# Kernel optimization log

Measured on AMD Instinct MI355X. Metric: run time of the kernel, lower is better.

The kernel has to match this reference:

```python
"""Hybrid bidirectional encoder trunk: DEPTH pre-norm residual layers, each with a
Griffin-style gated parallel token-mixing sub-layer (four mixers on one shared
RMS-normalised input) followed by a squared-ReLU MLP, then a final RMSNorm.

Token mixers (each 4 heads, 256 of the 1024 mixing channels):
  A: global grouped-query attention, per-head RMS-normed q/k, 2-D axial rotary
     (row = t // GRID_W on the first half of each head, column = t % GRID_W on the
     second half), swept in 128-query blocks.
  B: 2-D neighbourhood attention over the token grid, min(8, ROWS) x 16 clamped
     window, keys/values gathered per 128-query row-block, learned per-head
     2-D relative-offset bias.
  C: windowed grouped-query attention (|t - s| <= 128) with ALiBi distance
     penalty and a learned per-head sink logit, in banded 128-blocks.
  D: multi-head latent attention (low-rank q and kv compression, decoupled
     shared rotary key), swept in 128-query blocks.
Input  x: (BATCH, SEQ, D_MODEL) float32.  Output: (BATCH, SEQ, D_MODEL).
"""
import jax, jax.numpy as jnp
from jax import lax
import numpy as np

D_MODEL = 1024
BATCH = 2
SEQ = 16384
DEPTH = 2

GRID_W = 64
HEAD_DIM = 64
QB = 128
N_BRANCH = 4
BRANCH_W = 256
A_HEADS = 4
A_KV_HEADS = 2
B_HEADS = 4
NA_ROWS = 8
NA_COLS = 16
C_HEADS = 4
C_KV_HEADS = 2
WINDOW = 128
D_HEADS = 4
MLA_Q_RANK = 192
MLA_KV_RANK = 128
MLA_NOPE = 64
MLA_ROPE = 32
MLA_V = 64
D_FF = 4 * D_MODEL
ROPE_THETA = 10000.0
EPS = 1e-6

IN_SPLITS = (
    A_HEADS * HEAD_DIM, A_KV_HEADS * HEAD_DIM, A_KV_HEADS * HEAD_DIM,
    B_HEADS * HEAD_DIM, B_HEADS * HEAD_DIM, B_HEADS * HEAD_DIM,
    C_HEADS * HEAD_DIM, C_KV_HEADS * HEAD_DIM, C_KV_HEADS * HEAD_DIM,
    MLA_Q_RANK, MLA_KV_RANK, MLA_ROPE,
)
IN_W = sum(IN_SPLITS)


def rms_norm(x, g):
    x32 = x.astype(jnp.float32)
    y = x32 * lax.rsqrt(jnp.mean(x32 * x32, axis=-1, keepdims=True) + EPS)
    return y.astype(x.dtype) * g


def rope(x, pos):
    """Rotate-half rotary on the last dim of x (B, S, ..., d) with positions pos (S,)."""
    d = x.shape[-1]
    half = d // 2
    inv = jnp.power(ROPE_THETA, -jnp.arange(half, dtype=jnp.float32) / half)
    ang = pos.astype(jnp.float32)[:, None] * inv
    ang = ang.reshape((ang.shape[0],) + (1,) * (x.ndim - 3) + (half,))
    c, s = jnp.cos(ang).astype(x.dtype), jnp.sin(ang).astype(x.dtype)
    x1, x2 = x[..., :half], x[..., half:]
    return jnp.concatenate([x1 * c - x2 * s, x2 * c + x1 * s], axis=-1)


def axial_rope(x, row, col):
    half = x.shape[-1] // 2
    return jnp.concatenate([rope(x[..., :half], row), rope(x[..., half:], col)], axis=-1)


def global_attention(q, k, v, scale):
    """q (B,S,Hk,G,dq), k (B,S,Hk,dq), v (B,S,Hk,dv) -> (B,S,Hk*G*dv), 128-query blocks."""
    B, S, Hk, G, dq = q.shape
    nb = S // QB
    qb = q.reshape(B, nb, QB, Hk, G, dq).transpose(1, 0, 2, 3, 4, 5)

    def one(qblk):
        s = jnp.einsum('bqkgd,bskd->bkgqs', qblk, k).astype(jnp.float32) * scale
        p = jax.nn.softmax(s, axis=-1).astype(v.dtype)
        return jnp.einsum('bkgqs,bskd->bqkgd', p, v)

    o = lax.map(one, qb)
    return o.transpose(1, 0, 2, 3, 4, 5).reshape(B, S, Hk * G * v.shape[-1])


def neighbourhood_attention(q, k, v, rel_bias):
    """q,k,v (B,S,H,hd); rel_bias (H, 2*NA_ROWS-1, 2*NA_COLS-1) -> (B,S,H*hd)."""
    B, S, H, hd = q.shape
    rows = S // GRID_W
    wr, wc = min(NA_ROWS, rows), NA_COLS
    nk = wr * wc
    t = jnp.arange(S, dtype=jnp.int32)
    r, c = t // GRID_W, t % GRID_W
    rs = jnp.clip(r - wr // 2, 0, rows - wr)
    cs = jnp.clip(c - wc // 2, 0, GRID_W - wc)
    kr = rs[:, None] + jnp.arange(wr, dtype=jnp.int32)
    kc = cs[:, None] + jnp.arange(wc, dtype=jnp.int32)
    idx = (kr[:, :, None] * GRID_W + kc[:, None, :]).reshape(S, nk)
    dr = kr - r[:, None] + (NA_ROWS - 1)
    dc = kc - c[:, None] + (NA_COLS - 1)
    bidx = (dr[:, :, None] * (2 * NA_COLS - 1) + dc[:, None, :]).reshape(S, nk)
    table = rel_bias.reshape(H, -1).astype(jnp.float32)
    nb = S // QB
    qb = q.reshape(B, nb, QB, H, hd).transpose(1, 0, 2, 3, 4)
    scale = hd ** -0.5

    def one(args):
        qblk, ib, bb = args
        kg, vg = k[:, ib], v[:, ib]
        s = jnp.einsum('bqhd,bqkhd->bhqk', qblk, kg).astype(jnp.float32) * scale
        s = s + table[:, bb][None]
        p = jax.nn.softmax(s, axis=-1).astype(v.dtype)
        return jnp.einsum('bhqk,bqkhd->bqhd', p, vg)

    o = lax.map(one, (qb, idx.reshape(nb, QB, nk), bidx.reshape(nb, QB, nk)))
    return o.transpose(1, 0, 2, 3, 4).reshape(B, S, H * hd)


def window_sink_attention(q, k, v, sink):
    """q (B,S,Hk,G,hd), k/v (B,S,Hk,hd), sink (Hk*G,) -> (B,S,Hk*G*hd)."""
    B, S, Hk, G, hd = q.shape
    nb = S // QB
    qb = q.reshape(B, nb, QB, Hk, G, hd)

    def bands(a):
        ap = jnp.pad(a, ((0, 0), (QB, QB), (0, 0), (0, 0))).reshape(B, nb + 2, QB, Hk, a.shape[-1])
        return jnp.concatenate([ap[:, :-2], ap[:, 1:-1], ap[:, 2:]], axis=2)

    kb, vb = bands(k), bands(v)
    s = jnp.einsum('bnqkgd,bnskd->bnkgqs', qb, kb).astype(jnp.float32) * (hd ** -0.5)
    i = jnp.arange(QB, dtype=jnp.int32)
    l = jnp.arange(3 * QB, dtype=jnp.int32)
    diff = i[:, None] - l[None, :] + QB
    kpos = (jnp.arange(nb, dtype=jnp.int32)[:, None] - 1) * QB + l[None, :]
    mask = (jnp.abs(diff) <= WINDOW)[None] & ((kpos >= 0) & (kpos < S))[:, None, :]
    slopes = jnp.exp2(-8.0 * jnp.arange(1, Hk * G + 1, dtype=jnp.float32) / (Hk * G))
    alibi = -slopes.reshape(Hk, G)[:, :, None, None] * jnp.abs(diff).astype(jnp.float32)
    s = jnp.where(mask[None, :, None, None], s + alibi, -jnp.inf)
    sk = jnp.broadcast_to(sink.reshape(Hk, G)[:, :, None, None].astype(jnp.float32), s.shape[:-1] + (1,))
    p = jax.nn.softmax(jnp.concatenate([s, sk], axis=-1), axis=-1)[..., :-1].astype(v.dtype)
    o = jnp.einsum('bnkgqs,bnskd->bnqkgd', p, vb)
    return o.reshape(B, S, Hk * G * hd)


def setup_inputs(seed: int = 0) -> dict:
    key = jax.random.key(seed)
    ks = jax.random.split(key, 24)

    def nrm(k, shape, scale):
        return jax.random.normal(k, shape, jnp.float32) * scale

    D = D_MODEL
    return {
        "x": nrm(ks[0], (BATCH, SEQ, D), 1.0),
        "norm1_g": 1.0 + nrm(ks[1], (DEPTH, D), 0.05),
        "w_in": nrm(ks[2], (DEPTH, D, IN_W), D ** -0.5),
        "w_gate": nrm(ks[3], (DEPTH, D, N_BRANCH * D), D ** -0.5),
        "b_gate": nrm(ks[4], (DEPTH, N_BRANCH * D), 0.1),
        "a_q_norm_g": 1.0 + nrm(ks[5], (DEPTH, HEAD_DIM), 0.05),
        "a_k_norm_g": 1.0 + nrm(ks[6], (DEPTH, HEAD_DIM), 0.05),
        "b_rel_bias": nrm(ks[7], (DEPTH, B_HEADS, 2 * NA_ROWS - 1, 2 * NA_COLS - 1), 0.5),
        "c_sink": nrm(ks[8], (DEPTH, C_HEADS), 0.5),
        "d_q_norm_g": 1.0 + nrm(ks[9], (DEPTH, MLA_Q_RANK), 0.05),
        "d_kv_norm_g": 1.0 + nrm(ks[10], (DEPTH, MLA_KV_RANK), 0.05),
        "d_w_uq": nrm(ks[11], (DEPTH, MLA_Q_RANK, D_HEADS * (MLA_NOPE + MLA_ROPE)), MLA_Q_RANK ** -0.5),
        "d_w_ukv": nrm(ks[12], (DEPTH, MLA_KV_RANK, D_HEADS * (MLA_NOPE + MLA_V)), MLA_KV_RANK ** -0.5),
        "w_branch": nrm(ks[13], (DEPTH, N_BRANCH, BRANCH_W, D), BRANCH_W ** -0.5),
        "w_o": nrm(ks[14], (DEPTH, D, D), D ** -0.5),
        "norm2_g": 1.0 + nrm(ks[15], (DEPTH, D), 0.05),
        "w_ff1": nrm(ks[16], (DEPTH, D, D_FF), D ** -0.5),
        "w_ff2": nrm(ks[17], (DEPTH, D_FF, D), D_FF ** -0.5),
        "final_g": 1.0 + nrm(ks[18], (D,), 0.05),
    }


def reference(x, norm1_g, w_in, w_gate, b_gate, a_q_norm_g, a_k_norm_g, b_rel_bias,
              c_sink, d_q_norm_g, d_kv_norm_g, d_w_uq, d_w_ukv, w_branch, w_o,
              norm2_g, w_ff1, w_ff2, final_g):
    B, S, D = x.shape
    t = jnp.arange(S, dtype=jnp.int32)
    row, col = t // GRID_W, t % GRID_W
    cuts = np.cumsum(IN_SPLITS)[:-1].tolist()
    for l in range(DEPTH):
        h = rms_norm(x, norm1_g[l])
        (aq, ak, av, bq, bk, bv, cq, ck, cv,
         c_q, c_kv, k_rope) = jnp.split(h @ w_in[l], cuts, axis=-1)

        aq = rms_norm(aq.reshape(B, S, A_HEADS, HEAD_DIM), a_q_norm_g[l])
        ak = rms_norm(ak.reshape(B, S, A_KV_HEADS, HEAD_DIM), a_k_norm_g[l])
        aq = axial_rope(aq.reshape(B, S, A_KV_HEADS, A_HEADS // A_KV_HEADS, HEAD_DIM), row, col)
        ak = axial_rope(ak, row, col)
        o_a = global_attention(aq, ak, av.reshape(B, S, A_KV_HEADS, HEAD_DIM), HEAD_DIM ** -0.5)

        o_b = neighbourhood_attention(bq.reshape(B, S, B_HEADS, HEAD_DIM),
                                      bk.reshape(B, S, B_HEADS, HEAD_DIM),
                                      bv.reshape(B, S, B_HEADS, HEAD_DIM), b_rel_bias[l])

        o_c = window_sink_attention(cq.reshape(B, S, C_KV_HEADS, C_HEADS // C_KV_HEADS, HEAD_DIM),
                                    ck.reshape(B, S, C_KV_HEADS, HEAD_DIM),
                                    cv.reshape(B, S, C_KV_HEADS, HEAD_DIM), c_sink[l])

        qd = (rms_norm(c_q, d_q_norm_g[l]) @ d_w_uq[l]).reshape(B, S, D_HEADS, MLA_NOPE + MLA_ROPE)
        q_nope, q_rot = qd[..., :MLA_NOPE], rope(qd[..., MLA_NOPE:], t)
        kvd = (rms_norm(c_kv, d_kv_norm_g[l]) @ d_w_ukv[l]).reshape(B, S, D_HEADS, MLA_NOPE + MLA_V)
        k_nope, vd = kvd[..., :MLA_NOPE], kvd[..., MLA_NOPE:]
        k_rot = jnp.broadcast_to(rope(k_rope[:, :, None, :], t), (B, S, D_HEADS, MLA_ROPE))
        qd = jnp.concatenate([q_nope, q_rot], axis=-1)[:, :, :, None, :]
        kd = jnp.concatenate([k_nope, k_rot], axis=-1)
        o_d = global_attention(qd, kd, vd, (MLA_NOPE + MLA_ROPE) ** -0.5)

        br = jnp.stack([o_a, o_b, o_c, o_d], axis=2)
        y = jnp.einsum('bsnc,ncd->bsnd', br, w_branch[l])
        g = jax.nn.sigmoid(h @ w_gate[l] + b_gate[l]).reshape(B, S, N_BRANCH, D)
        x = x + jnp.sum(g * y, axis=2) @ w_o[l]

        h2 = rms_norm(x, norm2_g[l])
        x = x + jnp.square(jax.nn.relu(h2 @ w_ff1[l])) @ w_ff2[l]
    return rms_norm(x, final_g)
```

## Files before the change

kernel.hip:

```cpp
#include <hip/hip_runtime.h>
#include <hip/hip_cooperative_groups.h>
#include <cstdio>
#include <cstdint>
namespace cg = cooperative_groups;

#ifndef PROBE_DUP
#define PROBE_DUP 0
#endif
#ifndef MK_PER_PHASE
#define MK_PER_PHASE 0
#endif

namespace pg8 {
#define PG8_LAS __attribute__((address_space(3)))
typedef unsigned short bf16_t;
typedef short bf16x8 __attribute__((ext_vector_type(8)));
typedef float f32x4 __attribute__((ext_vector_type(4)));
typedef float f32x2 __attribute__((ext_vector_type(2)));
typedef unsigned u32x4 __attribute__((ext_vector_type(4)));
typedef unsigned u32x2 __attribute__((ext_vector_type(2)));
constexpr int BM = 256, BK = 64, HALF = 128, HTB = HALF * BK * 2, STAGE_BYTES = 8 * HTB, NXCD = 8, WGM = 8;

__host__ __device__ __forceinline__ int lds_byte(int r, int c) { const int st = (r >> 4) * 2 + (c >> 5), rr = r & 15, cc = c & 31, ob = rr * 64 + cc * 2; return st * 1024 + (ob ^ (((ob >> 9) & 1) << 5)); }
__host__ __device__ __forceinline__ void stage_rc(int b, int& R, int& C) { const int st = b / 1024, sb = b % 1024, swz = sb ^ (((sb >> 9) & 1) << 5); R = (st >> 1) * 16 + swz / 64; C = (st & 1) * 32 + (swz % 64) / 2; }
// ... 331 lines not shown
            const int ib = (kr - r + 7) * 31 + 15 - c + 4 * hi, wlo = cs - 4 * hi;
#pragma unroll
            for (int x = 0; x < 16; ++x) {
                const int kq = (x & 3) + 8 * (x >> 2);
                const int i0 = ((unsigned)(kq - wlo) < 16u) ? (ib + kq) : 465, i1 = ((unsigned)(kq + 32 - wlo) < 16u) ? (ib + kq + 32) : 465;
                p0[x] = fmaf(p0[x], P.cscale, tab[i0]); p1[x] = fmaf(p1[x], P.cscale, tab[i1]); }
        }
    } else if (MODE == 3) {
        int qpos = P.q0 + wid * 32 + r32; asm volatile("" : "+v"(qpos));
        const int kb = tt * 64, qw = P.q0 + wid * 32;
        if (kb > qw + 31 + 128 || kb + 63 < qw - 128) {
#pragma unroll
            for (int x = 0; x < 16; ++x) { p0[x] = NEG; p1[x] = NEG; }
        } else {
            const float qf = (float)(qpos - kb - 4 * hi), ns = -P.slope2;
#pragma unroll
            for (int x = 0; x < 16; ++x) {
                const float d0 = qf - (float)((x & 3) + 8 * (x >> 2)), d1 = d0 - 32.f;
                const float a0 = fabsf(d0), a1 = fabsf(d1);
                const float v0 = fmaf(a0, ns, p0[x] * P.cscale), v1 = fmaf(a1, ns, p1[x] * P.cscale);
                p0[x] = a0 <= 128.f ? v0 : NEG; p1[x] = a1 <= 128.f ? v1 : NEG; }
        }
    }
}

template <int MODE, bool NM = false>
__device__ __forceinline__ void attn_unit(const UnitP& P, char* lds) {
    constexpr int DQK = (MODE == 1) ? 96 : 64, NQ = DQK / 16, KP = (DQK == 64) ? 128 : 256;
    int tid = threadIdx.x; asm volatile("" : "+v"(tid));
    const int wid = __builtin_amdgcn_readfirstlane(tid >> 6), lane = tid & 63, r32 = lane & 31, hi = lane >> 5;
    char* V_lds = lds + OFF_V; char* K_lds = lds + OFF_K;
    float* ws = (float*)(lds + OFF_WS) + wid * 64; float* li_l = ws; float* al_l = ws + 32;
    const float* tab = (const float*)(lds + OFF_TAB);
    float m_reg = -1e30f, l_reg = 0; f32x16 o[2] = {}; bf16x8 qr[NQ];
    const bf16_t* Qw = P.Q + (size_t)(wid * 32 + r32) * P.ldq + hi * 8;
#pragma unroll
    for (int d0 = 0; d0 < NQ; ++d0) qr[d0] = *reinterpret_cast<const bf16x8*>(Qw + d0 * 16);
    if (MODE == 1) {
        const int pos = P.q0 + wid * 32 + r32;
        const f32x4 c0 = *(const f32x4*)(P.cosT + pos * 16 + hi * 8), c1 = *(const f32x4*)(P.cosT + pos * 16 + hi * 8 + 4);
        const f32x4 s0 = *(const f32x4*)(P.sinT + pos * 16 + hi * 8), s1 = *(const f32x4*)(P.sinT + pos * 16 + hi * 8 + 4);
        const float cc[8] = {c0[0], c0[1], c0[2], c0[3], c1[0], c1[1], c1[2], c1[3]}, ss[8] = {s0[0], s0[1], s0[2], s0[3], s1[0], s1[1], s1[2], s1[3]};
        const float sc = P.cscale;
#pragma unroll
        for (int d0 = 0; d0 < 4; ++d0) { u32x4 w = *reinterpret_cast<u32x4*>(&qr[d0]);
#pragma unroll
            for (int e = 0; e < 4; ++e) w[e] = cvtpk(bf_lo(w[e]) * sc, bf_hi(w[e]) * sc);
            qr[d0] = *reinterpret_cast<bf16x8*>(&w); }
        u32x4 w1 = *reinterpret_cast<u32x4*>(&qr[4]), w2 = *reinterpret_cast<u32x4*>(&qr[5]);
#pragma unroll
        for (int e = 0; e < 4; ++e) {
            const float x1a = bf_lo(w1[e]), x1b = bf_hi(w1[e]), x2a = bf_lo(w2[e]), x2b = bf_hi(w2[e]);
            const float ca = cc[2 * e], cb = cc[2 * e + 1], sa = ss[2 * e], sb = ss[2 * e + 1];
            w1[e] = cvtpk((x1a * ca - x2a * sa) * sc, (x1b * cb - x2b * sb) * sc);
            w2[e] = cvtpk((x2a * ca + x1a * sa) * sc, (x2b * cb + x1b * sb) * sc); }
        qr[4] = *reinterpret_cast<bf16x8*>(&w1); qr[5] = *reinterpret_cast<bf16x8*>(&w2);
    }
    const int srow = tid >> 3, sch = tid & 7;
    const int kst0 = kaddr<DQK>(srow, sch), kst1 = kaddr<DQK>(srow, 8 + (sch >> 1)) + (sch & 1) * 8, vst = v_st(srow, sch * 8);
    const int vb0 = (int)(uintptr_t)V_lds + v_rd_base(lane);
    const bf16_t* Kg = P.K + (size_t)srow * P.ldk + sch * 8;
    const bf16_t* Kg2 = P.K2 + (size_t)srow * 32 + sch * 4;
    const bf16_t* Vg = P.V + (size_t)srow * P.ldv + sch * 8;
    struct { u32x4 k0; u32x2 k1; u32x4 v; } sr_[2];
#define SLOAD(i, tile) do { const size_t _k = (size_t)(tile) * 64; sr_[i].k0 = *(const u32x4*)(Kg + _k * P.ldk); if (DQK == 96) sr_[i].k1 = *(const u32x2*)(Kg2 + _k * 32); \
    sr_[i].v = *(const u32x4*)(Vg + _k * P.ldv); } while (0)
#define SWRITE(b, i) do { *(u32x4*)(K_lds + (b) * SHM_K + kst0) = sr_[i].k0; if (DQK == 96) *(u32x2*)(K_lds + (b) * SHM_K + kst1) = sr_[i].k1; \
    *(u32x4*)(V_lds + (b) * SHM_V + vst) = sr_[i].v; } while (0)
#define SWAIT() do { if (DQK == 96) asm volatile("s_waitcnt vmcnt(3)" ::: "memory"); else asm volatile("s_waitcnt vmcnt(2)" ::: "memory"); } while (0)
#define RESC(a) do { if (__any((a) < 1.f)) { if (hi == 0) al_l[r32] = (a); asm volatile("s_waitcnt lgkmcnt(0)" ::: "memory"); \
    _Pragma("unroll") for (int d = 0; d < 2; ++d) _Pragma("unroll") for (int r = 0; r < 16; ++r) o[d][r] *= al_l[crow(r, hi)]; } } while (0)
#define FIX(p0, p1, tt) do { if (MODE >= 2) score_fix<MODE>(p0, p1, P, (tt), wid, r32, hi, tab); } while (0)
    f32x16 pA0, pA1, pB0, pB1; float alA, alB; bf16x8 pa0, pa1, pa2, pa3; const int NT = P.nt, T0 = P.t_lo;
    constexpr int SE = 0, SO = 1;
    constexpr bool FAST = (MODE < 2);
    f32x16 negm = {}; f32x16 ol = {};
    if (FAST) { m_reg = 0.f; asm volatile("" : "+v"(negm)); }
#define QKT(p0, p1, kb, tt) do { if (FAST) qkt_neg<DQK>(p0, p1, (kb), qr, negm, r32, hi); else { qkt<DQK>(p0, p1, (kb), qr, r32, hi); FIX(p0, p1, (tt)); } } while (0)
#define PSM(p0, p1, al) do { if (NM) { _Pragma("unroll") for (int r_ = 0; r_ < 16; ++r_) p0[r_] = __builtin_amdgcn_exp2f(p0[r_]); } else if (FAST) partialSM_fast<false>(p0, p1, m_reg, negm, al); else partialSM(p0, p1, m_reg, al); } while (0)
#define FSM(p0, p1, al) do { if (FAST) finishSM_fast(p0, p1, pa0, pa1, pa2, pa3); else finishSM(p0, p1, al, l_reg, pa0, pa1, pa2, pa3); } while (0)
#define PVT(vb) do { pv_one<0>(o[0], (vb), pa0, pa1, pa2, pa3); pv_one<1>(o[1], (vb), pa0, pa1, pa2, pa3); if (FAST) pv_ones(ol, pa0, pa1, pa2, pa3); } while (0)
#define RESC2(a) do { if (!NM && __any((a) < 1.f)) { if (hi == 0) al_l[r32] = (a); asm volatile("s_waitcnt lgkmcnt(0)" ::: "memory"); \
    _Pragma("unroll") for (int r = 0; r < 16; ++r) { const float f_ = al_l[crow(r, hi)]; o[0][r] *= f_; o[1][r] *= f_; if (FAST) ol[r] *= f_; } } } while (0)
    SLOAD(SE, T0); asm volatile("s_waitcnt vmcnt(0)" ::: "memory"); SWRITE(0, SE); __syncthreads();
    if (NM) { qkt_neg<DQK>(pA0, pA1, K_lds, qr, negm, r32, hi); PSM(pA0, pA1, alA); }
    else if (FAST) { qkt_neg<DQK>(pA0, pA1, K_lds, qr, negm, r32, hi); partialSM_fast<true>(pA0, pA1, m_reg, negm, alA); }
    else { qkt<DQK>(pA0, pA1, K_lds, qr, r32, hi); FIX(pA0, pA1, T0); partialSM(pA0, pA1, m_reg, alA); }
    SLOAD(SO, T0 + 1); if (2 < NT) SLOAD(SE, T0 + 2);
    SWAIT(); SWRITE(1, SO); __syncthreads();
    for (int j = 1; j + 1 < NT; j += 2) {
        SBAR(); QKT(pB0, pB1, K_lds + SHM_K, T0 + j);
        FSM(pA0, pA1, alA); SBAR();
        SLOAD(SO, T0 + j + 2); SBAR();
        PVT(vb0); PSM(pB0, pB1, alB);
        __syncthreads(); SWAIT(); SWRITE(0, SE);
        RESC2(alB); __syncthreads();
        SBAR(); QKT(pA0, pA1, K_lds, T0 + j + 1);
        FSM(pB0, pB1, alB); SBAR();
        if (j + 3 < NT) SLOAD(SE, T0 + j + 3); SBAR();
        PVT(vb0 + SHM_V); PSM(pA0, pA1, alA);
        __syncthreads(); SWAIT(); SWRITE(1, SO);
        RESC2(alA); __syncthreads();
    }
    SBAR(); QKT(pB0, pB1, K_lds + SHM_K, T0 + NT - 1);
    FSM(pA0, pA1, alA); SBAR();
    PVT(vb0); PSM(pB0, pB1, alB);
    __syncthreads(); RESC2(alB);
    FSM(pB0, pB1, alB); SBAR();
    PVT(vb0 + SHM_V);
    float rli[16];
    if (FAST) {
#pragma unroll
        for (int r = 0; r < 16; ++r) rli[r] = __builtin_amdgcn_rcpf(ol[r]);
    } else {
        if (MODE == 3) l_reg += __builtin_amdgcn_exp2f(P.sink2 - m_reg);
        if (hi == 0) li_l[r32] = l_reg; asm volatile("s_waitcnt lgkmcnt(0)" ::: "memory");
#pragma unroll
        for (int r = 0; r < 16; ++r) rli[r] = __builtin_amdgcn_rcpf(li_l[crow(r, hi)]);
    }
    bf16_t* Ow = P.O + (size_t)(wid * 32) * P.ldo;
#pragma unroll
    for (int r = 0; r < 16; ++r) { const int orow = crow(r, hi);
#pragma unroll
        for (int d0 = 0; d0 < 2; ++d0) { const unsigned w = cvtpk(o[d0][r] * rli[r], 0.f); Ow[(size_t)orow * P.ldo + d0 * 32 + r32] = (bf16_t)(w & 0xffffu); } }
#undef QKT
#undef PSM
#undef FSM
#undef PVT
#undef RESC2
    __syncthreads();
#undef SLOAD
#undef SWRITE
#undef SWAIT
#undef RESC
#undef FIX
}
#undef SBAR
}

typedef unsigned short bf16;
typedef float f32x4 __attribute__((ext_vector_type(4)));
typedef unsigned u32x4 __attribute__((ext_vector_type(4)));
typedef unsigned u32x2 __attribute__((ext_vector_type(2)));
#define LAS __attribute__((address_space(3)))

constexpr int T_TOK = 32768, SEQ = 16384, DM = 1024, FF = 4096, INW = 2144, INWP = 2304, DEPTH = 2;
constexpr float EPS = 1e-6f;
constexpr size_t MiB = 1u << 20;
constexpr size_t WS_COS = 1 * MiB, WS_SIN = 2 * MiB, WS_W = 4 * MiB, W_LAYER = 34 * MiB;
constexpr size_t WO_IN = 0, WO_G = WO_IN + (size_t)INWP * 1024 * 2, WO_D = WO_G + (size_t)4096 * 1024 * 2, WO_B = WO_D + (size_t)1024 * 384 * 2,
                 WO_O = WO_B + (size_t)4096 * 256 * 2, WO_1 = WO_O + (size_t)1024 * 1024 * 2, WO_2 = WO_1 + (size_t)4096 * 1024 * 2, WO_END = WO_2 + (size_t)4096 * 1024 * 2;
static_assert(WO_END <= W_LAYER, "weight map");
constexpr size_t WS_H = 72 * MiB, WS_BR = 136 * MiB, WS_BIG = 200 * MiB, WS_END = 456 * MiB;
constexpr size_t BIG_QKV = 0, BIG_DA = 144 * MiB, BIG_DX = 168 * MiB, BIG_KR = 232 * MiB;
constexpr int LDS_TOTAL = 147456;

#ifndef EN_MASK
#define EN_MASK 0xffff
#endif
#define EN(k) ((EN_MASK >> (k)) & 1)
#ifndef ATT_MASK
#define ATT_MASK 0xf
#endif
#define AEN(k) ((ATT_MASK >> (k)) & 1)
struct Params { const float* in[19]; float* out; unsigned char* ws; int ph_lo, ph_hi; };
constexpr int PAR_OFF = 139264;
__device__ __forceinline__ unsigned long long par_get(LAS unsigned char* lds, int i) {
    volatile LAS unsigned* pp = (volatile LAS unsigned*)(lds + PAR_OFF) + 2 * i;
    const unsigned lo = __builtin_amdgcn_readfirstlane(pp[0]), hi = __builtin_amdgcn_readfirstlane(pp[1]);
    return ((unsigned long long)hi << 32) | lo;
}
#define PIN(i) (kp.in[(i)])
#define PWS() (kp.ws)
#define POUT() (kp.out)

__device__ __forceinline__ unsigned f2bf(float f) { unsigned u = __builtin_bit_cast(unsigned, f); return (u + 0x7fffu + ((u >> 16) & 1u)) >> 16; }
__device__ __forceinline__ unsigned pk2(float lo, float hi) { return f2bf(lo) | (f2bf(hi) << 16); }
__device__ __forceinline__ float bflo(unsigned w) { return __uint_as_float(w << 16); }
__device__ __forceinline__ float bfhi(unsigned w) { return __uint_as_float(w & 0xffff0000u); }
__device__ __forceinline__ float wave_sum(float v) {
#pragma unroll
    for (int o = 1; o < 64; o <<= 1) v += __shfl_xor(v, o);
    return v;
}


#define XB_TMO      128
#define XB_XCNT(j)  (256  + 64 * (j))
#define XB_XSUB(j)  (1280 + 64 * (j))
#define XB_XGEN(j)  (2304 + 64 * (j))
#define XB_TOP      3328
#define XB_TOPGEN   3392
// ... 119 lines not shown
    f32x4 gv[4];
#pragma unroll
    for (int j = 0; j < 4; ++j) gv[j] = ((const f32x4*)g)[lane + 64 * j];
    for (int m = gw; m < T_TOK; m += 2 * NGW) {
        const int m2 = m + NGW;
        const f32x4* xr = (const f32x4*)(x + (size_t)m * DM) + lane;
        const f32x4* xr2 = (const f32x4*)(x + (size_t)(m2 < T_TOK ? m2 : m) * DM) + lane;
        f32x4 v[4], w[4]; float s = 0.f, s2 = 0.f;
#pragma unroll
        for (int j = 0; j < 4; ++j) { v[j] = xr[64 * j]; w[j] = xr2[64 * j]; }
#pragma unroll
        for (int j = 0; j < 4; ++j) { s += (v[j].x * v[j].x + v[j].y * v[j].y) + (v[j].z * v[j].z + v[j].w * v[j].w); s2 += (w[j].x * w[j].x + w[j].y * w[j].y) + (w[j].z * w[j].z + w[j].w * w[j].w); }
        const float rstd = 1.0f / sqrtf(wave_sum(s) * (1.f / DM) + EPS), rstd2 = 1.0f / sqrtf(wave_sum(s2) * (1.f / DM) + EPS);
        u32x2* o8 = (u32x2*)(out + (size_t)m * DM) + lane;
#pragma unroll
        for (int j = 0; j < 4; ++j) { u32x2 q; q.x = pk2(v[j].x * rstd * gv[j].x, v[j].y * rstd * gv[j].y); q.y = pk2(v[j].z * rstd * gv[j].z, v[j].w * rstd * gv[j].w); o8[64 * j] = q; }
        if (m2 < T_TOK) { u32x2* o82 = (u32x2*)(out + (size_t)m2 * DM) + lane;
#pragma unroll
            for (int j = 0; j < 4; ++j) { u32x2 q; q.x = pk2(w[j].x * rstd2 * gv[j].x, w[j].y * rstd2 * gv[j].y); q.y = pk2(w[j].z * rstd2 * gv[j].z, w[j].w * rstd2 * gv[j].w); o82[64 * j] = q; } }
    }
}
__device__ __forceinline__ void phase_norm_bf(const bf16* __restrict__ x, const float* __restrict__ g, bf16* __restrict__ out, int gw, int NGW, int lane) {
    asm volatile("" : "+v"(lane)); asm volatile("" : "+s"(gw));
    f32x4 gv[2][2];
#pragma unroll
    for (int j = 0; j < 2; ++j) { gv[j][0] = *(const f32x4*)(g + 8 * lane + 512 * j); gv[j][1] = *(const f32x4*)(g + 8 * lane + 512 * j + 4); }
    for (int m = gw; m < T_TOK; m += 2 * NGW) {
        const int m2 = (m + NGW) < T_TOK ? (m + NGW) : m;
        u32x4 a[2], b[2];
#pragma unroll
        for (int j = 0; j < 2; ++j) { a[j] = *(const u32x4*)(x + (size_t)m * DM + 8 * lane + 512 * j); b[j] = *(const u32x4*)(x + (size_t)m2 * DM + 8 * lane + 512 * j); }
        float s1 = 0.f, s2 = 0.f;
#pragma unroll
        for (int j = 0; j < 2; ++j)
#pragma unroll
            for (int e = 0; e < 4; ++e) { const float p = bflo(a[j][e]), q = bfhi(a[j][e]), r = bflo(b[j][e]), t = bfhi(b[j][e]); s1 += p * p + q * q; s2 += r * r + t * t; }
        const float rs1 = 1.0f / sqrtf(wave_sum(s1) * (1.f / DM) + EPS), rs2 = 1.0f / sqrtf(wave_sum(s2) * (1.f / DM) + EPS);
#pragma unroll
        for (int j = 0; j < 2; ++j) { u32x4 w1, w2;
#pragma unroll
            for (int e = 0; e < 4; ++e) { const float g0 = gv[j][e >> 1][(e & 1) * 2], g1 = gv[j][e >> 1][(e & 1) * 2 + 1];
                w1[e] = pk2(bflo(a[j][e]) * rs1 * g0, bfhi(a[j][e]) * rs1 * g1); w2[e] = pk2(bflo(b[j][e]) * rs2 * g0, bfhi(b[j][e]) * rs2 * g1); }
            *(u32x4*)(out + (size_t)m * DM + 8 * lane + 512 * j) = w1;
            if (m2 != m) *(u32x4*)(out + (size_t)m2 * DM + 8 * lane + 512 * j) = w2; }
    }
}
__device__ __forceinline__ void phase_final_norm(const bf16* __restrict__ x, const float* __restrict__ g, float* __restrict__ out, int gw, int NGW, int lane) {
    asm volatile("" : "+v"(lane)); asm volatile("" : "+s"(gw));
    f32x4 gv[2][2];
#pragma unroll
    for (int j = 0; j < 2; ++j) { gv[j][0] = *(const f32x4*)(g + 8 * lane + 512 * j); gv[j][1] = *(const f32x4*)(g + 8 * lane + 512 * j + 4); }
    for (int m = gw; m < T_TOK; m += 2 * NGW) {
        const int m2 = (m + NGW) < T_TOK ? (m + NGW) : m;
        u32x4 a[2], b[2];
#pragma unroll
        for (int j = 0; j < 2; ++j) { a[j] = *(const u32x4*)(x + (size_t)m * DM + 8 * lane + 512 * j); b[j] = *(const u32x4*)(x + (size_t)m2 * DM + 8 * lane + 512 * j); }
        float s1 = 0.f, s2 = 0.f;
#pragma unroll
        for (int j = 0; j < 2; ++j)
#pragma unroll
            for (int e = 0; e < 4; ++e) { const float p = bflo(a[j][e]), q = bfhi(a[j][e]), r = bflo(b[j][e]), t = bfhi(b[j][e]); s1 += p * p + q * q; s2 += r * r + t * t; }
        const float rs1 = 1.0f / sqrtf(wave_sum(s1) * (1.f / DM) + EPS), rs2 = 1.0f / sqrtf(wave_sum(s2) * (1.f / DM) + EPS);
#pragma unroll
        for (int j = 0; j < 2; ++j) {
            float* o1 = out + (size_t)m * DM + 8 * lane + 512 * j; float* o2 = out + (size_t)m2 * DM + 8 * lane + 512 * j;
            const f32x4 x0 = (f32x4){bflo(a[j][0]), bfhi(a[j][0]), bflo(a[j][1]), bfhi(a[j][1])}, x1 = (f32x4){bflo(a[j][2]), bfhi(a[j][2]), bflo(a[j][3]), bfhi(a[j][3])};
            const f32x4 y0 = (f32x4){bflo(b[j][0]), bfhi(b[j][0]), bflo(b[j][1]), bfhi(b[j][1])}, y1 = (f32x4){bflo(b[j][2]), bfhi(b[j][2]), bflo(b[j][3]), bfhi(b[j][3])};
            *(f32x4*)o1 = x0 * rs1 * gv[j][0]; *(f32x4*)(o1 + 4) = x1 * rs1 * gv[j][1];
            if (m2 != m) { *(f32x4*)o2 = y0 * rs2 * gv[j][0]; *(f32x4*)(o2 + 4) = y1 * rs2 * gv[j][1]; } }
    }
}

__device__ __forceinline__ void phase_prep(const Params& kp, LAS unsigned char* lds, int l, int gw, int NGW, int lane) {
    asm volatile("" : "+v"(lane)); asm volatile("" : "+s"(gw));
    unsigned char* const ws_ = PWS();
    bf16* QKV = (bf16*)(ws_ + WS_BIG + BIG_QKV); bf16* DA = (bf16*)(ws_ + WS_BIG + BIG_DA); bf16* KR = (bf16*)(ws_ + WS_BIG + BIG_KR);
    const float* cosT = (const float*)(ws_ + WS_COS); const float* sinT = (const float*)(ws_ + WS_SIN);
    const float* gq = PIN(5) + l * 64; const float* gk = PIN(6) + l * 64; const float* gdq = PIN(9) + l * 192; const float* gdkv = PIN(10) + l * 128;
    const int m16 = lane & 15;
    const f32x4 gq4 = *(const f32x4*)(gq + m16 * 4), gk4 = *(const f32x4*)(gk + m16 * 4);
    const f32x4 gdq4 = lane < 48 ? *(const f32x4*)(gdq + lane * 4) : (f32x4){0.f, 0.f, 0.f, 0.f};
    const f32x4 gdkv4 = lane < 32 ? *(const f32x4*)(gdkv + lane * 4) : (f32x4){0.f, 0.f, 0.f, 0.f};
    const float CA = 0.125f * 1.4426950408889634f;
    for (int t = gw; t < T_TOK; t += NGW) {
        bf16* row = QKV + (size_t)t * INWP;
        const int tin = t & (SEQ - 1), prow = tin >> 6, pcol = tin & 63;
        const int blk = m16 >> 3, i0 = (m16 & 7) * 4, ti = i0 & 15; const bool isx2 = i0 >= 16;
        const int posA = blk ? pcol : prow;
        const u32x2 wq = *(const u32x2*)(row + 4 * lane);
        const u32x2 wk = lane < 32 ? *(const u32x2*)(row + 256 + 4 * lane) : (u32x2){0u, 0u};
        const u32x2 wcq = lane < 48 ? *(const u32x2*)(row + 1792 + 4 * lane) : (u32x2){0u, 0u};
        const u32x2 wckv = lane < 32 ? *(const u32x2*)(row + 1984 + 4 * lane) : (u32x2){0u, 0u};
        const u32x2 wkr = lane < 8 ? *(const u32x2*)(row + 2112 + 4 * lane) : (u32x2){0u, 0u};
        const f32x4 cA = *(const f32x4*)(cosT + posA * 16 + ti), sA = *(const f32x4*)(sinT + posA * 16 + ti);
        const f32x4 cD = *(const f32x4*)(cosT + tin * 16 + ti), sD = *(const f32x4*)(sinT + tin * 16 + ti);
#pragma unroll
        for (int pass = 0; pass < 2; ++pass) {
            const bool act = (pass == 0) || (lane < 32);
            bf16* ptr = row + pass * 256 + 4 * lane;
            const u32x2 w = pass == 0 ? wq : wk;
            float x[4] = {bflo(w.x), bfhi(w.x), bflo(w.y), bfhi(w.y)};
            float ss = (x[0] * x[0] + x[1] * x[1]) + (x[2] * x[2] + x[3] * x[3]);
            ss += __shfl_xor(ss, 1); ss += __shfl_xor(ss, 2); ss += __shfl_xor(ss, 4); ss += __shfl_xor(ss, 8);
            const float rstd = 1.0f / sqrtf(ss * (1.f / 64.f) + EPS);
            const f32x4 g4 = pass == 0 ? gq4 : gk4;
            float y[4], o[4];
#pragma unroll
            for (int e = 0; e < 4; ++e) y[e] = x[e] * rstd * g4[e];
#pragma unroll
            for (int e = 0; e < 4; ++e) { const float pr = __shfl_xor(y[e], 4); o[e] = isx2 ? (y[e] * cA[e] + pr * sA[e]) : (y[e] * cA[e] - pr * sA[e]); if (pass == 0) o[e] *= CA; }
            if (act) { u32x2 ow; ow.x = pk2(o[0], o[1]); ow.y = pk2(o[2], o[3]); *(u32x2*)ptr = ow; }
        }
        {
            float x[4] = {bflo(wcq.x), bfhi(wcq.x), bflo(wcq.y), bfhi(wcq.y)};
            const float ss = wave_sum((x[0] * x[0] + x[1] * x[1]) + (x[2] * x[2] + x[3] * x[3]));
            const float rstd = 1.0f / sqrtf(ss * (1.f / 192.f) + EPS);
            if (lane < 48) { u32x2 ow; ow.x = pk2(x[0] * rstd * gdq4[0], x[1] * rstd * gdq4[1]); ow.y = pk2(x[2] * rstd * gdq4[2], x[3] * rstd * gdq4[3]); *(u32x2*)(DA + (size_t)t * 384 + 4 * lane) = ow; }
        }
        {
            float x[4] = {bflo(wckv.x), bfhi(wckv.x), bflo(wckv.y), bfhi(wckv.y)};
            const float ss = wave_sum((x[0] * x[0] + x[1] * x[1]) + (x[2] * x[2] + x[3] * x[3]));
            const float rstd = 1.0f / sqrtf(ss * (1.f / 128.f) + EPS);
            u32x2 ow; ow.x = pk2(x[0] * rstd * gdkv4[0], x[1] * rstd * gdkv4[1]); ow.y = pk2(x[2] * rstd * gdkv4[2], x[3] * rstd * gdkv4[3]);
            if (lane >= 32) { ow.x = 0u; ow.y = 0u; }
            if (lane < 48) *(u32x2*)(DA + (size_t)t * 384 + 192 + 4 * lane) = ow;
        }
        {
            float x[4] = {bflo(wkr.x), bfhi(wkr.x), bflo(wkr.y), bfhi(wkr.y)};
            float o[4];
#pragma unroll
            for (int e = 0; e < 4; ++e) { const float pr = __shfl_xor(x[e], 4); o[e] = isx2 ? (x[e] * cD[e] + pr * sD[e]) : (x[e] * cD[e] - pr * sD[e]); }
            if (lane < 8) { u32x2 ow; ow.x = pk2(o[0], o[1]); ow.y = pk2(o[2], o[3]); *(u32x2*)(KR + (size_t)t * 32 + 4 * lane) = ow; }
        }
    }
}

__device__ __forceinline__ void phase_attention(const Params& kp, LAS unsigned char* lds, int l, char* ldsg, int vcu, int G) {
    asm volatile("" : "+s"(vcu));
    unsigned char* const ws_ = PWS();
    const bf16* QKV = (const bf16*)(ws_ + WS_BIG + BIG_QKV); const bf16* DX = (const bf16*)(ws_ + WS_BIG + BIG_DX); const bf16* KR = (const bf16*)(ws_ + WS_BIG + BIG_KR);
    bf16* BR = (bf16*)(ws_ + WS_BR);
    const int upc = (512 + G - 1) / G, u0 = vcu * upc, u1 = (u0 + upc) < 512 ? (u0 + upc) : 512;
    const float L2E = 1.4426950408889634f;
    att::UnitP P;
    P.cosT = (const float*)(ws_ + WS_COS); P.sinT = (const float*)(ws_ + WS_SIN); P.slope2 = 0.f; P.sink2 = 0.f; P.cscale = 1.f; P.K2 = nullptr;
    bool nomaxA;
    { const int ln = threadIdx.x & 63; float gq = fabsf(PIN(5)[l * 64 + ln]), gk = fabsf(PIN(6)[l * 64 + ln]);
#pragma unroll
      for (int o_ = 1; o_ < 64; o_ <<= 1) { gq = fmaxf(gq, __shfl_xor(gq, o_)); gk = fmaxf(gk, __shfl_xor(gk, o_)); }
      const float bound2 = 8.f * gq * gk * L2E * 1.02f;
      nomaxA = __builtin_amdgcn_readfirstlane(bound2 <= 40.f ? 1 : 0) != 0; }
    if (AEN(0)) for (int u = u0; u < u1; ++u) { const int bh = u >> 6, qb = u & 63, b = bh >> 2, h = bh & 3; const size_t r0 = (size_t)b * SEQ;
        P.Q = QKV + (r0 + qb * 256) * INWP + h * 64; P.K = QKV + r0 * INWP + 256 + (h >> 1) * 64; P.V = QKV + r0 * INWP + 384 + (h >> 1) * 64; P.O = BR + (r0 + qb * 256) * 1024 + h * 64;
        P.ldq = INWP; P.ldk = INWP; P.ldv = INWP; P.ldo = 1024; P.t_lo = 0; P.nt = 256; P.q0 = qb * 256;
        if (nomaxA) att::attn_unit<0, true>(P, ldsg); else att::attn_unit<0, false>(P, ldsg); }
    if (AEN(1)) for (int u = u0; u < u1; ++u) { const int bh = u >> 6, qb = u & 63, b = bh >> 2, h = bh & 3; const size_t r0 = (size_t)b * SEQ;
        P.Q = DX + (r0 + qb * 256) * 1024 + h * 96; P.K = DX + r0 * 1024 + 384 + h * 128; P.V = DX + r0 * 1024 + 384 + h * 128 + 64; P.K2 = KR + r0 * 32; P.O = BR + (r0 + qb * 256) * 1024 + 768 + h * 64;
        P.ldq = 1024; P.ldk = 1024; P.ldv = 1024; P.ldo = 1024; P.t_lo = 0; P.nt = 256; P.q0 = qb * 256; P.cscale = 0.10206207261596575f * L2E;
        att::attn_unit<1>(P, ldsg); }
    if (AEN(3)) for (int u = u0; u < u1; ++u) { const int bh = u >> 6, qb = u & 63, b = bh >> 2, h = bh & 3; const size_t r0 = (size_t)b * SEQ;
        P.Q = QKV + (r0 + qb * 256) * INWP + 1280 + h * 64; P.K = QKV + r0 * INWP + 1536 + (h >> 1) * 64; P.V = QKV + r0 * INWP + 1664 + (h >> 1) * 64; P.O = BR + (r0 + qb * 256) * 1024 + 512 + h * 64;
        P.ldq = INWP; P.ldk = INWP; P.ldv = INWP; P.ldo = 1024; P.q0 = qb * 256;
        int lo = qb * 4 - 2, hi = qb * 4 + 6; lo = lo < 0 ? 0 : lo; hi = hi > 256 ? 256 : hi; P.t_lo = lo; P.nt = hi - lo;
        P.cscale = 0.125f * L2E; P.slope2 = __builtin_amdgcn_exp2f(-2.f * (float)(h + 1)) * L2E; P.sink2 = PIN(8)[l * 4 + h] * L2E;
        att::attn_unit<3>(P, ldsg); }
    if (AEN(2)) for (int u = u0; u < u1; ++u) { const int bh = u >> 6, qb = u & 63, b = bh >> 2, h = bh & 3; const size_t r0 = (size_t)b * SEQ;
        { float* tab = (float*)(ldsg + att::OFF_TAB); const float* src = PIN(7) + ((size_t)l * 4 + h) * 465;
          for (int i = threadIdx.x; i < 466; i += 512) tab[i] = i < 465 ? src[i] * L2E : -INFINITY;
          __syncthreads(); }
        P.Q = QKV + (r0 + qb * 256) * INWP + 512 + h * 64; P.K = QKV + r0 * INWP + 768 + h * 64; P.V = QKV + r0 * INWP + 1024 + h * 64; P.O = BR + (r0 + qb * 256) * 1024 + 256 + h * 64;
        P.ldq = INWP; P.ldk = INWP; P.ldv = INWP; P.ldo = 1024; P.q0 = qb * 256;
        const int ra = qb * 4, rb = qb * 4 + 3;
        int lo = ra - 4; lo = lo < 0 ? 0 : (lo > 248 ? 248 : lo);
        int hi = rb - 4; hi = hi < 0 ? 0 : (hi > 248 ? 248 : hi); hi += 8;
        if ((hi - lo) & 1) { if (hi < 256) ++hi; else --lo; }
        P.t_lo = lo; P.nt = hi - lo; P.cscale = 0.125f * L2E;
        att::attn_unit<2>(P, ldsg); }
}

template <int S_>
__device__ __forceinline__ void run_sub(const Params& kp, int l, LAS unsigned char* lds, unsigned char* lds_raw, int gw, int NGW, int lane, int vcu, int G, int bx) {
    constexpr int s = S_;
    unsigned char* ws = PWS();
    bf16* H = (bf16*)POUT();
    bf16* XR = (bf16*)(ws + WS_H);
    bf16* BR = (bf16*)(ws + WS_BR); bf16* BIG = (bf16*)(ws + WS_BIG);
    unsigned char* wb = ws + WS_W + (size_t)l * W_LAYER;
    pg8::StaticOrder S;
    if constexpr (s == 0) { if (EN(1)) { if (l == 0) phase_norm(PIN(0), PIN(1), H, gw, NGW, lane); else phase_norm_bf(XR, PIN(1) + l * DM, H, gw, NGW, lane); } }
    else if constexpr (s == 2) { if (EN(3)) phase_prep(kp, lds, l, gw, NGW, lane); }
    else if constexpr (s == 4) { if (EN(5)) { phase_attention(kp, lds, l, (char*)lds_raw, vcu, G); if (PROBE_DUP == 1 && l == 0) { __syncthreads(); phase_attention(kp, lds, l, (char*)lds_raw, vcu, G); } } }
    else if constexpr (s == 8) { if (EN(9)) phase_norm_bf(XR, PIN(15) + l * DM, H, gw, NGW, lane); }
    else if constexpr (s == 1 || s == 3 || s == 5) {
        if (EN(2)) {
        pg8::Gemm g; pg8::EpiBf16<0> E;
        if (s == 1) { g = pg8::Gemm{H, (const bf16*)(wb + WO_IN), T_TOK, INWP, DM, DM, DM, 30, 0}; E = pg8::EpiBf16<0>{BIG + BIG_QKV / 2, INWP}; }
        else if (s == 3) { g = pg8::Gemm{BIG + BIG_DA / 2, (const bf16*)(wb + WO_D), T_TOK, 1024, 384, 384, 384, 30, 0}; E = pg8::EpiBf16<0>{BIG + BIG_DX / 2, 1024}; }
        else { g = pg8::Gemm{BR, (const bf16*)(wb + WO_B), T_TOK, 4096, 256, 1024, 256, 2, 256}; E = pg8::EpiBf16<0>{BIG, 4096}; }
        S.init(T_TOK, g.N, G, bx);
        pg8::gemm_phase<pg8::EpiBf16<0>, true>(lds, g, S, E); } }
    else if constexpr (s == 6) {
        if (EN(7)) {
        pg8::Gemm g{H, (const bf16*)(wb + WO_G), T_TOK, 4096, DM, DM, DM, 30, 0}; S.init(T_TOK, 4096, G, bx);
        pg8::EpiMerge E{BIG, PIN(4) + (size_t)l * 4096, BR};
        pg8::gemm_phase<pg8::EpiMerge, true>(lds, g, S, E); } }
    else if constexpr (s == 9) {
        if (EN(10)) {
        pg8::Gemm g{H, (const bf16*)(wb + WO_1), T_TOK, FF, DM, DM, DM, 30, 0}; S.init(T_TOK, FF, G, bx);
        pg8::EpiBf16<1> E{BIG, FF};
        pg8::gemm_phase<pg8::EpiBf16<1>, true>(lds, g, S, E);
        if (PROBE_DUP == 2 && l == 0) pg8::gemm_phase<pg8::EpiBf16<1>, true>(lds, g, S, E); } }
    else {
        if (EN(8)) {
        pg8::Gemm g;
        if (s == 7) g = pg8::Gemm{BR, (const bf16*)(wb + WO_O), T_TOK, DM, DM, DM, DM, 30, 0};
        else g = pg8::Gemm{BIG, (const bf16*)(wb + WO_2), T_TOK, DM, FF, FF, FF, 30, 0};
        S.init(T_TOK, DM, G, bx);
// ... 56 lines not shown
```

Measured before the change: 5.962 ms.

## Skip fully masked key tiles in windowed attention and prefetch prep-phase token rows

Result: no change. 5.940 ms (-0.4%).

```diff
diff --git a/kernel.hip b/kernel.hip
--- a/kernel.hip
+++ b/kernel.hip
@@ -437,32 +437,44 @@
 #define PVT(vb) do { pv_one<0>(o[0], (vb), pa0, pa1, pa2, pa3); pv_one<1>(o[1], (vb), pa0, pa1, pa2, pa3); if (FAST) pv_ones(ol, pa0, pa1, pa2, pa3); } while (0)
 #define RESC2(a) do { if (!NM && __any((a) < 1.f)) { if (hi == 0) al_l[r32] = (a); asm volatile("s_waitcnt lgkmcnt(0)" ::: "memory"); \
     _Pragma("unroll") for (int r = 0; r < 16; ++r) { const float f_ = al_l[crow(r, hi)]; o[0][r] *= f_; o[1][r] *= f_; if (FAST) ol[r] *= f_; } } } while (0)
+#define SKIPT(tt) ((MODE == 2) ? (((tt) < sk_lo_) || ((tt) > sk_hi_)) : (MODE == 3) ? (((tt) < sk_lo_) || ((tt) > sk_hi_)) : false)
+    int sk_lo_ = 0, sk_hi_ = 0x7fffffff;
+    if (MODE == 2) { const int r_ = (P.q0 >> 6) + (wid >> 1); int rs_ = r_ - 4; rs_ = rs_ < 0 ? 0 : (rs_ > 248 ? 248 : rs_); sk_lo_ = rs_; sk_hi_ = rs_ + 7; }
+    if (MODE == 3) { const int qw_ = P.q0 + wid * 32;
+        int lo_ = qw_ - 128 - 63; lo_ = lo_ < 0 ? 0 : lo_; sk_lo_ = (lo_ + 63) >> 6; sk_hi_ = (qw_ + 159) >> 6; }
+    bool skA = false, skB = false;
     SLOAD(SE, T0); asm volatile("s_waitcnt vmcnt(0)" ::: "memory"); SWRITE(0, SE); __syncthreads();
-    if (NM) { qkt_neg<DQK>(pA0, pA1, K_lds, qr, negm, r32, hi); PSM(pA0, pA1, alA); }
+    skA = SKIPT(T0);
+    if (skA) { alA = 1.f; }
+    else if (NM) { qkt_neg<DQK>(pA0, pA1, K_lds, qr, negm, r32, hi); PSM(pA0, pA1, alA); }
     else if (FAST) { qkt_neg<DQK>(pA0, pA1, K_lds, qr, negm, r32, hi); partialSM_fast<true>(pA0, pA1, m_reg, negm, alA); }
     else { qkt<DQK>(pA0, pA1, K_lds, qr, r32, hi); FIX(pA0, pA1, T0); partialSM(pA0, pA1, m_reg, alA); }
     SLOAD(SO, T0 + 1); if (2 < NT) SLOAD(SE, T0 + 2);
     SWAIT(); SWRITE(1, SO); __syncthreads();
     for (int j = 1; j + 1 < NT; j += 2) {
-        SBAR(); QKT(pB0, pB1, K_lds + SHM_K, T0 + j);
-        FSM(pA0, pA1, alA); SBAR();
+        skB = SKIPT(T0 + j);
+        SBAR(); if (!skB) QKT(pB0, pB1, K_lds + SHM_K, T0 + j);
+        if (!skA) FSM(pA0, pA1, alA); SBAR();
         SLOAD(SO, T0 + j + 2); SBAR();
-        PVT(vb0); PSM(pB0, pB1, alB);
+        if (!skA) PVT(vb0); if (!skB) PSM(pB0, pB1, alB); else alB = 1.f;
         __syncthreads(); SWAIT(); SWRITE(0, SE);
         RESC2(alB); __syncthreads();
-        SBAR(); QKT(pA0, pA1, K_lds, T0 + j + 1);
-        FSM(pB0, pB1, alB); SBAR();
+        skA = SKIPT(T0 + j + 1);
+        SBAR(); if (!skA) QKT(pA0, pA1, K_lds, T0 + j + 1);
+        if (!skB) FSM(pB0, pB1, alB); SBAR();
         if (j + 3 < NT) SLOAD(SE, T0 + j + 3); SBAR();
-        PVT(vb0 + SHM_V); PSM(pA0, pA1, alA);
+        if (!skB) PVT(vb0 + SHM_V); if (!skA) PSM(pA0, pA1, alA); else alA = 1.f;
         __syncthreads(); SWAIT(); SWRITE(1, SO);
         RESC2(alA); __syncthreads();
     }
-    SBAR(); QKT(pB0, pB1, K_lds + SHM_K, T0 + NT - 1);
-    FSM(pA0, pA1, alA); SBAR();
-    PVT(vb0); PSM(pB0, pB1, alB);
+    skB = SKIPT(T0 + NT - 1);
+    SBAR(); if (!skB) QKT(pB0, pB1, K_lds + SHM_K, T0 + NT - 1);
+    if (!skA) FSM(pA0, pA1, alA); SBAR();
+    if (!skA) PVT(vb0); if (!skB) PSM(pB0, pB1, alB); else alB = 1.f;
     __syncthreads(); RESC2(alB);
-    FSM(pB0, pB1, alB); SBAR();
-    PVT(vb0 + SHM_V);
+    if (!skB) { FSM(pB0, pB1, alB); SBAR();
+        PVT(vb0 + SHM_V); }
+#undef SKIPT
     float rli[16];
     if (FAST) {
 #pragma unroll
@@ -748,18 +760,21 @@
     const f32x4 gdq4 = lane < 48 ? *(const f32x4*)(gdq + lane * 4) : (f32x4){0.f, 0.f, 0.f, 0.f};
     const f32x4 gdkv4 = lane < 32 ? *(const f32x4*)(gdkv + lane * 4) : (f32x4){0.f, 0.f, 0.f, 0.f};
     const float CA = 0.125f * 1.4426950408889634f;
+    struct PTok { u32x2 wq, wk, wcq, wckv, wkr; f32x4 cA, sA, cD, sD; };
+    const int blk = m16 >> 3, i0 = (m16 & 7) * 4, ti = i0 & 15; const bool isx2 = i0 >= 16;
+#define PREP_LOAD(T_, D_) do { const bf16* row_ = QKV + (size_t)(T_) * INWP; const int tin_ = (T_) & (SEQ - 1); const int posA_ = blk ? (tin_ & 63) : (tin_ >> 6); \
+        D_.wq = *(const u32x2*)(row_ + 4 * lane); \
+        D_.wk = lane < 32 ? *(const u32x2*)(row_ + 256 + 4 * lane) : (u32x2){0u, 0u}; \
+        D_.wcq = lane < 48 ? *(const u32x2*)(row_ + 1792 + 4 * lane) : (u32x2){0u, 0u}; \
+        D_.wckv = lane < 32 ? *(const u32x2*)(row_ + 1984 + 4 * lane) : (u32x2){0u, 0u}; \
+        D_.wkr = lane < 8 ? *(const u32x2*)(row_ + 2112 + 4 * lane) : (u32x2){0u, 0u}; \
+        D_.cA = *(const f32x4*)(cosT + posA_ * 16 + ti); D_.sA = *(const f32x4*)(sinT + posA_ * 16 + ti); \
+        D_.cD = *(const f32x4*)(cosT + tin_ * 16 + ti); D_.sD = *(const f32x4*)(sinT + tin_ * 16 + ti); } while (0)
+    PTok cur; if (gw < T_TOK) PREP_LOAD(gw, cur);
     for (int t = gw; t < T_TOK; t += NGW) {
         bf16* row = QKV + (size_t)t * INWP;
-        const int tin = t & (SEQ - 1), prow = tin >> 6, pcol = tin & 63;
-        const int blk = m16 >> 3, i0 = (m16 & 7) * 4, ti = i0 & 15; const bool isx2 = i0 >= 16;
-        const int posA = blk ? pcol : prow;
-        const u32x2 wq = *(const u32x2*)(row + 4 * lane);
-        const u32x2 wk = lane < 32 ? *(const u32x2*)(row + 256 + 4 * lane) : (u32x2){0u, 0u};
-        const u32x2 wcq = lane < 48 ? *(const u32x2*)(row + 1792 + 4 * lane) : (u32x2){0u, 0u};
-        const u32x2 wckv = lane < 32 ? *(const u32x2*)(row + 1984 + 4 * lane) : (u32x2){0u, 0u};
-        const u32x2 wkr = lane < 8 ? *(const u32x2*)(row + 2112 + 4 * lane) : (u32x2){0u, 0u};
-        const f32x4 cA = *(const f32x4*)(cosT + posA * 16 + ti), sA = *(const f32x4*)(sinT + posA * 16 + ti);
-        const f32x4 cD = *(const f32x4*)(cosT + tin * 16 + ti), sD = *(const f32x4*)(sinT + tin * 16 + ti);
+        PTok nxt = cur; if (t + NGW < T_TOK) PREP_LOAD(t + NGW, nxt);
+        const u32x2 wq = cur.wq, wk = cur.wk, wcq = cur.wcq, wckv = cur.wckv, wkr = cur.wkr; const f32x4 cA = cur.cA, sA = cur.sA, cD = cur.cD, sD = cur.sD;
 #pragma unroll
         for (int pass = 0; pass < 2; ++pass) {
             const bool act = (pass == 0) || (lane < 32);
@@ -798,7 +813,9 @@
             for (int e = 0; e < 4; ++e) { const float pr = __shfl_xor(x[e], 4); o[e] = isx2 ? (x[e] * cD[e] + pr * sD[e]) : (x[e] * cD[e] - pr * sD[e]); }
             if (lane < 8) { u32x2 ow; ow.x = pk2(o[0], o[1]); ow.y = pk2(o[2], o[3]); *(u32x2*)(KR + (size_t)t * 32 + 4 * lane) = ow; }
         }
-    }
+        cur = nxt;
+    }
+#undef PREP_LOAD
 }
 
 __device__ __forceinline__ void phase_attention(const Params& kp, LAS unsigned char* lds, int l, char* ldsg, int vcu, int G) {
```
